# Kernel tuning notes

Measured on AMD Instinct MI355X. Metric: run time of the kernel, lower is better.

## Reference

```python
import math
import jax, jax.numpy as jnp
from jax import lax

D_MODEL = 1024
BATCH = 32
SEQ = 256
DEPTH = 4
DEC_BATCH = 8
DEC_SEQ = 4096
PAST_LEN = 256

GRID_W = 64
N_EVEN = (DEPTH + 1) // 2
N_ODD = DEPTH // 2
A_WIDTH = D_MODEL // 2
A_GROUPS = 4
A_CH = A_WIDTH // A_GROUPS
CHUNK = 128
B_WIDTH = D_MODEL // 2
HYENA_ORDER = 2
FILTER_BANDS = 16
FILTER_EMB = 2 * FILTER_BANDS + 1
FILTER_HIDDEN = 64
IN_EVEN = 2 * A_WIDTH + (HYENA_ORDER + 1) * B_WIDTH
MIX_EVEN = A_WIDTH + B_WIDTH
MLA_HEADS = 8
Q_RANK = D_MODEL // 2
KV_RANK = D_MODEL // 4
NOPE_DIM = 128
ROPE_DIM = 64
V_DIM = 128
QK_DIM = NOPE_DIM + ROPE_DIM
ROPE_BASE = 10000.0
Q_BLOCK = 128
D_FF = ((8 * D_MODEL // 3 + 127) // 128) * 128
EPS = 1e-6


def rmsnorm(x, g):
    xf = x.astype(jnp.float32)
    y = xf * lax.rsqrt(jnp.mean(xf * xf, axis=-1, keepdims=True) + EPS)
    return (y * g.astype(jnp.float32)).astype(x.dtype)


def dwconv3(x, w, b):
    xp = jnp.pad(x, ((0, 0), (1, 1), (0, 0)))
    return xp[:, :-2] * w[0] + xp[:, 1:-1] * w[1] + xp[:, 2:] * w[2] + b


def adaln(cond, w, b):
    m = jax.nn.silu(cond) @ w + b
    return jnp.split(m[:, None, :], 6, axis=-1)


def axial_rope(x, seq_len):
    rows = seq_len // GRID_W
    row = jnp.repeat(jnp.arange(rows), GRID_W)
    col = jnp.tile(jnp.arange(GRID_W), rows)
    half = ROPE_DIM // 2
    inv = 1.0 / (ROPE_BASE ** (jnp.arange(0, half, 2, dtype=jnp.float32) / half))

    def rot(xa, pos):
        ang = pos.astype(jnp.float32)[:, None] * inv[None]
        cos = jnp.cos(ang)[None, :, None, :]
        sin = jnp.sin(ang)[None, :, None, :]
        x1, x2 = jnp.split(xa.astype(jnp.float32), 2, axis=-1)
        return jnp.concatenate([x1 * cos - x2 * sin, x2 * cos + x1 * sin], axis=-1)

    xr, xc = jnp.split(x, 2, axis=-1)
    return jnp.concatenate([rot(xr, row), rot(xc, col)], axis=-1).astype(x.dtype)


def rope_heads(x, seq_len):
    return jnp.concatenate([x[..., :NOPE_DIM], axial_rope(x[..., NOPE_DIM:], seq_len)], axis=-1)


def hyena_filters(L, w1, b1, w2, b2, w3, freq, decay):
    f32 = jnp.float32
    t = jnp.arange(L, dtype=f32)
    tn = t / L
    bands = jnp.arange(1, FILTER_BANDS + 1, dtype=f32)
    ang = (2.0 * math.pi) * tn[:, None] * bands[None]
    z = jnp.concatenate([tn[:, None], jnp.sin(ang), jnp.cos(ang)], axis=-1)
    fr = freq.astype(f32)
    h = jnp.sin(fr * (z @ w1.astype(f32) + b1.astype(f32)))
    h = jnp.sin(fr * (h @ w2.astype(f32) + b2.astype(f32)))
    h = (h @ w3.astype(f32)).reshape(L, HYENA_ORDER, B_WIDTH)
    dist = jnp.abs(t - L // 2) / L
    h = h * jnp.exp(-jnp.abs(decay.astype(f32))[None] * dist[:, None, None])
    return h / (jnp.sum(jnp.abs(h), axis=0, keepdims=True) + EPS)


def long_conv(u, h, d):
    L = u.shape[1]
    n = 2 * L
    y = jnp.fft.irfft(jnp.fft.rfft(u, n=n, axis=1) * jnp.fft.rfft(h, n=n, axis=0)[None], n=n, axis=1)
    return y[:, L // 2: L // 2 + L] + u * d.astype(jnp.float32)


def even_mixer(h, P, i):
    B, L, _ = h.shape
    p = h @ P['mix_w_in'][i]
    u, v = jnp.split(jax.nn.gelu(p[..., :2 * A_WIDTH]), 2, axis=-1)
    v = v.reshape(B, L // CHUNK, CHUNK, A_GROUPS, A_CH)
    s = jnp.einsum('gpq,bnqgc->bnpgc', P['sgu_w'][i], v) + P['sgu_b'][i].T[None, None, :, :, None]
    a_out = u * s.reshape(B, L, A_WIDTH)
    xb = dwconv3(p[..., 2 * A_WIDTH:], P['hy_conv_w'][i], P['hy_conv_b'][i]).astype(jnp.float32)
    vb, x1, x2 = jnp.split(xb, 3, axis=-1)
    filt = hyena_filters(L, P['hy_f_w1'][i], P['hy_f_b1'][i], P['hy_f_w2'][i], P['hy_f_b2'][i],
                         P['hy_f_w3'][i], P['hy_f_freq'][i], P['hy_decay'][i])
    d = P['hy_d'][i]
    z = x1 * long_conv(vb, filt[:, 0], d[0])
    z = x2 * long_conv(z, filt[:, 1], d[1])
    return jnp.concatenate([a_out, z.astype(h.dtype)], axis=-1) @ P['mix_w_out'][i]


def mla_queries(h, P, j):
    B, L, _ = h.shape
    q = (rmsnorm(h @ P['mla_w_dq'][j], P['mla_q_norm'][j]) @ P['mla_w_uq'][j]).reshape(B, L, MLA_HEADS, QK_DIM)
    return rmsnorm(q, P['mla_q_head_norm'][j])


def mla_compress(h, P, j):
    dkv = h @ P['mla_w_dkv'][j]
    return rmsnorm(dkv[..., :KV_RANK], P['mla_kv_norm'][j]), dkv[..., KV_RANK:]


def mla_expand(ckv, krope, P, j):
    B, L, _ = ckv.shape
    kv = (ckv @ P['mla_w_ukv'][j]).reshape(B, L, MLA_HEADS, NOPE_DIM + V_DIM)
    k = jnp.concatenate([kv[..., :NOPE_DIM],
                         jnp.broadcast_to(krope[:, :, None, :], (B, L, MLA_HEADS, ROPE_DIM))], axis=-1)
    return rmsnorm(k, P['mla_k_head_norm'][j]), kv[..., NOPE_DIM:]


def block_attention(q, k, v):
    B, Lq, H, Dk = q.shape
    nb = Lq // Q_BLOCK
    scale = 1.0 / math.sqrt(Dk)
    qb = q.reshape(B, nb, Q_BLOCK, H, Dk).transpose(1, 0, 2, 3, 4)

    def one(qblk):
        s = jnp.einsum('bqhd,bkhd->bhqk', qblk, k).astype(jnp.float32) * scale
        pr = jax.nn.softmax(s, axis=-1)
        return jnp.einsum('bhqk,bkhd->bqhd', pr.astype(v.dtype), v)

    out = lax.map(one, qb)
    return out.transpose(1, 0, 2, 3, 4).reshape(B, Lq, H * v.shape[-1])


def conv_ffn(h, P, l):
    up = dwconv3(h @ P['ffn_w_up'][l], P['ffn_conv_w'][l], P['ffn_conv_b'][l])
    g, u = jnp.split(up, 2, axis=-1)
    return (jax.nn.silu(g) * u) @ P['ffn_w_down'][l]


def trunk(x, cond, P, ctx_cache):
    B, L, _ = x.shape
    latent = ctx_cache is not None
    new_ckv = []
    new_kr = []
    for l in range(DEPTH):
        sh1, sc1, g1, sh2, sc2, g2 = adaln(cond, P['ada_w'][l], P['ada_b'][l])
        h = rmsnorm(x, P['norm_g'][l, 0]) * (1.0 + sc1) + sh1
        if l % 2 == 0:
            out = even_mixer(h, P, l // 2)
        else:
            j = l // 2
            q = mla_queries(h, P, j)
            ckv, kr = mla_compress(h, P, j)
            k, v = mla_expand(ckv, kr, P, j)
            if latent:
                q = rope_heads(q, L)
                k = rope_heads(k, L)
                kc, vc = mla_expand(ctx_cache[0][:, j], ctx_cache[1][:, j], P, j)
                k = jnp.concatenate([k, kc], axis=1)
                v = jnp.concatenate([v, vc], axis=1)
            else:
                new_ckv.append(ckv)
                new_kr.append(kr)
            out = block_attention(q, k, v) @ P['mla_w_o'][j]
        x = x + g1 * out
        h = rmsnorm(x, P['norm_g'][l, 1]) * (1.0 + sc2) + sh2
        x = x + g2 * conv_ffn(h, P, l)
    return x, new_ckv, new_kr


def setup_inputs(seed: int = 0) -> dict:
    key = jax.random.key(seed)
    ks = iter(jax.random.split(key, 64))

    def nrm(shape, scale):
        return jax.random.normal(next(ks), shape, jnp.float32) * scale

    def gain(shape):
        return 1.0 + nrm(shape, 0.05)

    D = D_MODEL
    return {
        'x_prompt': nrm((BATCH, SEQ, D), 1.0),
        'x_sample': nrm((DEC_BATCH, DEC_SEQ, D), 1.0),
        'cache_ckv': nrm((DEC_BATCH, N_ODD, PAST_LEN, KV_RANK), 1.0),
        'cache_krope': nrm((DEC_BATCH, N_ODD, PAST_LEN, ROPE_DIM), 1.0),
        'c': nrm((DEC_BATCH, D), 1.0),
        'c_ctx': nrm((D,), 1.0),
        'ada_w': nrm((DEPTH, D, 6 * D), 0.5 * D ** -0.5),
        'ada_b': nrm((DEPTH, 6 * D), 0.02),
        'norm_g': gain((DEPTH, 2, D)),
        'mix_w_in': nrm((N_EVEN, D, IN_EVEN), D ** -0.5),
        'sgu_w': nrm((N_EVEN, A_GROUPS, CHUNK, CHUNK), CHUNK ** -0.5),
        'sgu_b': nrm((N_EVEN, A_GROUPS, CHUNK), 0.02),
        'hy_conv_w': nrm((N_EVEN, 3, (HYENA_ORDER + 1) * B_WIDTH), 3 ** -0.5),
        'hy_conv_b': nrm((N_EVEN, (HYENA_ORDER + 1) * B_WIDTH), 0.02),
        'hy_f_w1': nrm((N_EVEN, FILTER_EMB, FILTER_HIDDEN), FILTER_EMB ** -0.5),
        'hy_f_b1': nrm((N_EVEN, FILTER_HIDDEN), 0.02),
        'hy_f_w2': nrm((N_EVEN, FILTER_HIDDEN, FILTER_HIDDEN), FILTER_HIDDEN ** -0.5),
        'hy_f_b2': nrm((N_EVEN, FILTER_HIDDEN), 0.02),
        'hy_f_w3': nrm((N_EVEN, FILTER_HIDDEN, HYENA_ORDER * B_WIDTH), FILTER_HIDDEN ** -0.5),
        'hy_f_freq': 1.0 + nrm((N_EVEN, FILTER_HIDDEN), 0.1),
        'hy_decay': jax.random.uniform(next(ks), (N_EVEN, HYENA_ORDER, B_WIDTH), jnp.float32, 3.0, 15.0),
        'hy_d': nrm((N_EVEN, HYENA_ORDER, B_WIDTH), 0.1),
        'mix_w_out': nrm((N_EVEN, MIX_EVEN, D), MIX_EVEN ** -0.5),
        'mla_w_dq': nrm((N_ODD, D, Q_RANK), D ** -0.5),
        'mla_q_norm': gain((N_ODD, Q_RANK)),
        'mla_w_uq': nrm((N_ODD, Q_RANK, MLA_HEADS * QK_DIM), Q_RANK ** -0.5),
        'mla_w_dkv': nrm((N_ODD, D, KV_RANK + ROPE_DIM), D ** -0.5),
        'mla_kv_norm': gain((N_ODD, KV_RANK)),
        'mla_w_ukv': nrm((N_ODD, KV_RANK, MLA_HEADS * (NOPE_DIM + V_DIM)), KV_RANK ** -0.5),
        'mla_q_head_norm': gain((N_ODD, QK_DIM)),
        'mla_k_head_norm': gain((N_ODD, QK_DIM)),
        'mla_w_o': nrm((N_ODD, MLA_HEADS * V_DIM, D), (MLA_HEADS * V_DIM) ** -0.5),
        'ffn_w_up': nrm((DEPTH, D, 2 * D_FF), D ** -0.5),
        'ffn_conv_w': nrm((DEPTH, 3, 2 * D_FF), 3 ** -0.5),
        'ffn_conv_b': nrm((DEPTH, 2 * D_FF), 0.02),
        'ffn_w_down': nrm((DEPTH, D_FF, D), D_FF ** -0.5),
    }


def reference(x_prompt, x_sample, cache_ckv, cache_krope, c, c_ctx,
              ada_w, ada_b, norm_g,
              mix_w_in, sgu_w, sgu_b, hy_conv_w, hy_conv_b,
              hy_f_w1, hy_f_b1, hy_f_w2, hy_f_b2, hy_f_w3, hy_f_freq, hy_decay, hy_d, mix_w_out,
              mla_w_dq, mla_q_norm, mla_w_uq, mla_w_dkv, mla_kv_norm, mla_w_ukv,
              mla_q_head_norm, mla_k_head_norm, mla_w_o,
              ffn_w_up, ffn_conv_w, ffn_conv_b, ffn_w_down):
    P = {
        'ada_w': ada_w, 'ada_b': ada_b, 'norm_g': norm_g,
        'mix_w_in': mix_w_in, 'sgu_w': sgu_w, 'sgu_b': sgu_b,
        'hy_conv_w': hy_conv_w, 'hy_conv_b': hy_conv_b,
        'hy_f_w1': hy_f_w1, 'hy_f_b1': hy_f_b1, 'hy_f_w2': hy_f_w2, 'hy_f_b2': hy_f_b2,
        'hy_f_w3': hy_f_w3, 'hy_f_freq': hy_f_freq, 'hy_decay': hy_decay, 'hy_d': hy_d,
        'mix_w_out': mix_w_out,
        'mla_w_dq': mla_w_dq, 'mla_q_norm': mla_q_norm, 'mla_w_uq': mla_w_uq,
        'mla_w_dkv': mla_w_dkv, 'mla_kv_norm': mla_kv_norm, 'mla_w_ukv': mla_w_ukv,
        'mla_q_head_norm': mla_q_head_norm, 'mla_k_head_norm': mla_k_head_norm, 'mla_w_o': mla_w_o,
        'ffn_w_up': ffn_w_up, 'ffn_conv_w': ffn_conv_w, 'ffn_conv_b': ffn_conv_b, 'ffn_w_down': ffn_w_down,
    }
    y_prompt, ckv_list, kr_list = trunk(x_prompt, c_ctx[None, :], P, None)
    new_cache_ckv = jnp.stack(ckv_list, axis=1)
    new_cache_krope = jnp.stack(kr_list, axis=1)
# ... rest of the reference not shown
```

## Files before the change

### kernel.hip

```cpp
#include <hip/hip_runtime.h>
#include <hip/hip_cooperative_groups.h>
#include <cstdio>
namespace cg = cooperative_groups;

typedef unsigned short u16;
using bf16x8 = __attribute__((ext_vector_type(8))) short;
using f32x4 = __attribute__((ext_vector_type(4))) float;
using f32x16 = __attribute__((ext_vector_type(16))) float;
#define DI __device__ __forceinline__

constexpr int T = 40960;
constexpr int TP = 8192;
constexpr int TK = 43008;
constexpr float EPS = 1e-6f;
constexpr size_t LDS_BYTES = 139264;

constexpr size_t OFF_WMIXIN = 0;
constexpr size_t OFF_WMIXOUT = OFF_WMIXIN + (size_t)2 * 2560 * 1024 * 2;
constexpr size_t OFF_WDQKV = OFF_WMIXOUT + (size_t)2 * 1024 * 1024 * 2;
constexpr size_t OFF_WUQ = OFF_WDQKV + (size_t)2 * 1024 * 1024 * 2;
constexpr size_t OFF_WUKV = OFF_WUQ + (size_t)2 * 1536 * 512 * 2;
constexpr size_t OFF_WO = OFF_WUKV + (size_t)2 * 2048 * 256 * 2;
constexpr size_t OFF_WSGU = OFF_WO + (size_t)2 * 1024 * 1024 * 2;
constexpr size_t OFF_WUP = OFF_WSGU + (size_t)2 * 4 * 128 * 128 * 2;
// ... 685 lines not shown
  u16* MIX = (u16*)(p.ws() + OFF_B + B_MIX);
  const float* sb = p.in(11) + i * 512;
  for (int u = blockIdx.x; u < 640; u += gridDim.x) {
    const int g = u / 160, tm = u % 160;
    auto epi = [=](int m, int n, f32x4 v, uint2 uu) {
      const int chunk = m >> 7, c = m & 127;
      const int t = chunk * 128 + n;
      const float bias = sb[g * 128 + n];
      u16* dst = MIX + (size_t)t * 1024 + g * 128 + c;
      *(uint2*)dst = pack4(lo16(uu.x) * (v[0] + bias), hi16(uu.x) * (v[1] + bias), lo16(uu.y) * (v[2] + bias), hi16(uu.y) * (v[3] + bias));
    };
    auto pre = [=](int m, int n) { return *(const uint2*)(MIX + (size_t)((m >> 7) * 128 + n) * 1024 + g * 128 + (m & 127)); };
    gemm_tile<false>(VT + (size_t)g * 320 * 128 * 128, 128, W + (size_t)g * 16384, 128, 128, tm * 256, 0, smem, epi, pre);
  }
}

DI size_t prt_off(int kind, int b, int cp) {
  return kind ? (size_t)(TP + b * 4096) * 1536 + (size_t)cp * 4096 : (size_t)(b * 256) * 1536 + (size_t)cp * 256;
}
DI size_t zt_off(int kind, int b, int c) {
  return kind ? (size_t)(TP + b * 4096) * 512 + (size_t)c * 4096 : (size_t)(b * 256) * 512 + (size_t)c * 256;
}
DI void phase_conv(const PV& p, int i, int ord, char* smem) {
  const int tid = TIDX(), lane = tid & 63, wid = tid >> 6;
  const u16* PRT = (const u16*)(p.ws() + OFF_B + B_PRT);
  const u16* FILT = (const u16*)(p.ws() + OFF_FILT);
  const u16* Z1 = (const u16*)(p.ws() + OFF_A + A_Z1);
  u16* ZO = (u16*)(p.ws() + OFF_A + (ord ? A_Z2 : A_Z1));
  const float* cw = p.in(12) + (size_t)i * 3 * 1536;
  const float* cb = p.in(13) + (size_t)i * 1536;
  u16* hc = (u16*)smem;
  char* Ub = smem + 68096;
  for (int u = blockIdx.x; u < 1024; u += gridDim.x) {
    const int kind = u < 512 ? 1 : 0, c = u & 511;
    const int L = kind ? 4096 : 256, NB = kind ? 8 : 32, LB = L >> 6, DD = L >> 7;
    const int US = (L + 8) * 2;
    const size_t fbase = ((size_t)(i * 2 + ord) * 512 + c) * 4352 + (kind ? 256 : 0);
    __syncthreads();
    {
      u16* tmp = (u16*)Ub;
      for (int idx = tid; idx < (L >> 3); idx += 512) *(uint4*)(tmp + idx * 8) = *(const uint4*)(FILT + fbase + idx * 8);
      __syncthreads();
      for (int idx = tid; idx < 8 * (L + 136); idx += 512) {
        const int cpy = idx / (L + 136), m = idx - cpy * (L + 136);
        const int x = L + 63 - m - cpy;
        hc[cpy * 4256 + m] = (x >= 0 && x < L) ? tmp[x] : (u16)0;
      }
      __syncthreads();
    }
    {
      const int ncr = L >> 3, total = NB * ncr;
      const float w0 = cw[c], w1 = cw[1536 + c], w2 = cw[3072 + c], bb = cb[c];
      for (int id = tid; id < total; id += 512) {
        const int b = id / ncr, t = (id - b * ncr) * 8;
        uint4 o;
        if (ord == 0) {
          const u16* src = PRT + prt_off(kind, b, c) + t;
          const uint4 raw = *(const uint4*)src;
          float e[10];
          e[0] = t > 0 ? bf2f(src[-1]) : 0.f;
          e[9] = t + 8 < L ? bf2f(src[8]) : 0.f;
          e[1] = lo16(raw.x); e[2] = hi16(raw.x); e[3] = lo16(raw.y); e[4] = hi16(raw.y);
          e[5] = lo16(raw.z); e[6] = hi16(raw.z); e[7] = lo16(raw.w); e[8] = hi16(raw.w);
          float r[8];
#pragma unroll
          for (int k = 0; k < 8; ++k) r[k] = w0 * e[k] + w1 * e[k + 1] + w2 * e[k + 2] + bb;
          o.x = pack2(r[0], r[1]); o.y = pack2(r[2], r[3]); o.z = pack2(r[4], r[5]); o.w = pack2(r[6], r[7]);
        } else {
          o = *(const uint4*)(Z1 + zt_off(kind, b, c) + t);
        }
        *(uint4*)(Ub + b * US + t * 2) = o;
      }
    }
    __syncthreads();
    const int ncols = LB * NB;
    if (wid * 64 < ncols) {
      const int il = lane & 31, q = lane >> 5;
      int t1c[2], bc[2];
#pragma unroll
      for (int nt = 0; nt < 2; ++nt) { const int col = wid * 64 + nt * 32 + il; t1c[nt] = col / NB; bc[nt] = col % NB; }
      const int t1lo = (wid * 64) / NB, t1hi = (wid * 64 + 63) / NB;
      const int dlo = max(-DD, t1lo - (LB - 1)), dhi = min(DD, t1hi);
      const int cpy = 7 - (il & 7);
      const char* abase = (const char*)hc + cpy * 8512 + 2 * (L / 2 + 63 - il - cpy + 8 * q);
      f32x16 acc[2][2];
#pragma unroll
      for (int a = 0; a < 2; ++a)
#pragma unroll
        for (int b = 0; b < 2; ++b)
#pragma unroll
          for (int r = 0; r < 16; ++r) acc[a][b][r] = 0.f;
      for (int d = dlo; d <= dhi; ++d) {
        bf16x8 bfr[2][4];
#pragma unroll
        for (int nt = 0; nt < 2; ++nt) {
          const int s1 = t1c[nt] - d;
          const bool valid = s1 >= 0 && s1 < LB;
          const char* bp = Ub + bc[nt] * US + ((valid ? s1 : 0) * 64 + 8 * q) * 2;
#pragma unroll
          for (int ks = 0; ks < 4; ++ks) {
            bf16x8 v = *(const bf16x8*)(bp + ks * 32);
            if (!valid) v = bf16x8{0, 0, 0, 0, 0, 0, 0, 0};
            bfr[nt][ks] = v;
          }
        }
#pragma unroll
        for (int mt = 0; mt < 2; ++mt)
#pragma unroll
          for (int ks = 0; ks < 4; ++ks) {
            const bf16x8 af = *(const bf16x8*)(abase + 2 * (-64 * d - 32 * mt + 16 * ks));
#pragma unroll
            for (int nt = 0; nt < 2; ++nt) acc[mt][nt] = __builtin_amdgcn_mfma_f32_32x32x16_bf16(af, bfr[nt][ks], acc[mt][nt], 0, 0, 0);
          }
      }
      const float dsk = p.in(21)[(i * 2 + ord) * 512 + c];
      const int gc = 512 * (ord + 1) + c;
      const float w0 = cw[gc], w1 = cw[1536 + gc], w2 = cw[3072 + gc], bb = cb[gc];
#pragma unroll
      for (int nt = 0; nt < 2; ++nt) {
        const int b = bc[nt];
        const u16* xrow = PRT + prt_off(kind, b, gc);
        u16* orow = ZO + zt_off(kind, b, c);
#pragma unroll
        for (int mt = 0; mt < 2; ++mt)
#pragma unroll
          for (int g = 0; g < 4; ++g) {
            const int t = 64 * t1c[nt] + mt * 32 + 8 * g + 4 * q;
            const uint2 uu = *(const uint2*)(Ub + b * US + t * 2);
            const uint2 xx = *(const uint2*)(xrow + t);
            const float em = t > 0 ? bf2f(xrow[t - 1]) : 0.f;
            const float ep = t + 4 < L ? bf2f(xrow[t + 4]) : 0.f;
            const float e0 = lo16(xx.x), e1 = hi16(xx.x), e2 = lo16(xx.y), e3 = hi16(xx.y);
            const float x0 = w0 * em + w1 * e0 + w2 * e1 + bb;
            const float x1 = w0 * e0 + w1 * e1 + w2 * e2 + bb;
            const float x2 = w0 * e1 + w1 * e2 + w2 * e3 + bb;
            const float x3 = w0 * e2 + w1 * e3 + w2 * ep + bb;
            const float y0 = acc[mt][nt][4 * g + 0] + lo16(uu.x) * dsk;
            const float y1 = acc[mt][nt][4 * g + 1] + hi16(uu.x) * dsk;
            const float y2 = acc[mt][nt][4 * g + 2] + lo16(uu.y) * dsk;
            const float y3 = acc[mt][nt][4 * g + 3] + hi16(uu.y) * dsk;
            *(uint2*)(orow + t) = pack4(x0 * y0, x1 * y1, x2 * y2, x3 * y3);
          }
      }
    }
  }
  __syncthreads();
}

DI void phase_ztrans(const PV& p, char* smem) {
  const int tid = TIDX();
  const u16* Z2 = (const u16*)(p.ws() + OFF_A + A_Z2);
  u16* MIX = (u16*)(p.ws() + OFF_B + B_MIX);
  u16* tl = (u16*)smem;
  for (int u = blockIdx.x; u < 640 * 8; u += gridDim.x) {
    const int tt0 = (u >> 3) * 64, c0 = (u & 7) * 64;
    const int kind = tt0 >= TP ? 1 : 0;
    const int b = kind ? (tt0 - TP) >> 12 : tt0 >> 8;
    const int tl0 = kind ? (tt0 - TP) & 4095 : tt0 & 255;
    __syncthreads();
    { const int c = tid >> 3, ch = tid & 7;
      *(uint4*)(tl + c * 72 + ch * 8) = *(const uint4*)(Z2 + zt_off(kind, b, c0 + c) + tl0 + ch * 8); }
    __syncthreads();
    { const int tr = tid >> 3, cc = (tid & 7) * 8;
      uint4 o;
      o.x = (unsigned)tl[(cc + 0) * 72 + tr] | ((unsigned)tl[(cc + 1) * 72 + tr] << 16);
      o.y = (unsigned)tl[(cc + 2) * 72 + tr] | ((unsigned)tl[(cc + 3) * 72 + tr] << 16);
      o.z = (unsigned)tl[(cc + 4) * 72 + tr] | ((unsigned)tl[(cc + 5) * 72 + tr] << 16);
      o.w = (unsigned)tl[(cc + 6) * 72 + tr] | ((unsigned)tl[(cc + 7) * 72 + tr] << 16);
      *(uint4*)(MIX + (size_t)(tt0 + tr) * 1024 + 512 + c0 + cc) = o; }
  }
  __syncthreads();
}

struct EpiResid {
  float* X; const float* x0; const float* x1; const float* gate; int lx;
  DI void operator()(const f32x4 (&acc)[2][2][4][2], int pm, int pn, int wr, int wc, int fr, int fq) const {
    const int rowt = pm * 256, col0 = pn * 256 + wc * 32 + 4 * fq;
    const float* gr = gate + (size_t)condrow(rowt) * 6144 + col0;
    const float* xb = lx == 0 ? (rowt < TP ? x0 + (size_t)rowt * 1024 : x1 + (size_t)(rowt - TP) * 1024) : X + (size_t)rowt * 1024;
    float4 g[2][2];
#pragma unroll
    for (int bj = 0; bj < 2; ++bj)
#pragma unroll
      for (int n = 0; n < 2; ++n) g[bj][n] = *(const float4*)(gr + bj * 128 + n * 16);
#pragma unroll
    for (int ai = 0; ai < 2; ++ai)
#pragma unroll
      for (int mh = 0; mh < 2; ++mh) {
        float4 xo[2][2][2];
#pragma unroll
        for (int mm = 0; mm < 2; ++mm)
#pragma unroll
          for (int bj = 0; bj < 2; ++bj)
#pragma unroll
            for (int n = 0; n < 2; ++n)
              xo[mm][bj][n] = *(const float4*)(xb + (size_t)(wr * 64 + fr + ai * 128 + (2 * mh + mm) * 16) * 1024 + col0 + bj * 128 + n * 16);
#pragma unroll
        for (int mm = 0; mm < 2; ++mm)
#pragma unroll
          for (int bj = 0; bj < 2; ++bj)
#pragma unroll
            for (int n = 0; n < 2; ++n) {
              const f32x4 v = acc[ai][bj][2 * mh + mm][n];
              const float4 x = xo[mm][bj][n], gg = g[bj][n];
              float4 o; o.x = x.x + gg.x * v[0]; o.y = x.y + gg.y * v[1]; o.z = x.z + gg.z * v[2]; o.w = x.w + gg.w * v[3];
              *(float4*)(X + (size_t)(rowt + wr * 64 + fr + ai * 128 + (2 * mh + mm) * 16) * 1024 + col0 + bj * 128 + n * 16) = o;
            }
      }
  }
};
struct EpiResidHalf {
  float* X; const float* x0; const float* x1; const float* gate; int lx;
  DI void operator()(const f32x4 (&acc)[2][4][2], int pm, int pn, int nh, int wr, int wc, int fr, int fq) const {
    const int rowt = pm * 256, col0 = pn * 256 + nh * 128 + wc * 32 + 4 * fq;
    const float* gr = gate + (size_t)condrow(rowt) * 6144 + col0;
    const float* xb = lx == 0 ? (rowt < TP ? x0 + (size_t)rowt * 1024 : x1 + (size_t)(rowt - TP) * 1024) : X + (size_t)rowt * 1024;
    float4 g[2];
#pragma unroll
    for (int n = 0; n < 2; ++n) g[n] = *(const float4*)(gr + n * 16);
#pragma unroll
    for (int ai = 0; ai < 2; ++ai) {
      float4 xo[4][2];
#pragma unroll
      for (int m = 0; m < 4; ++m)
#pragma unroll
        for (int n = 0; n < 2; ++n) xo[m][n] = *(const float4*)(xb + (size_t)(wr * 64 + fr + ai * 128 + m * 16) * 1024 + col0 + n * 16);
#pragma unroll
      for (int m = 0; m < 4; ++m)
#pragma unroll
        for (int n = 0; n < 2; ++n) {
          const f32x4 v = acc[ai][m][n];
          const float4 x = xo[m][n], gg = g[n];
          float4 o; o.x = x.x + gg.x * v[0]; o.y = x.y + gg.y * v[1]; o.z = x.z + gg.z * v[2]; o.w = x.w + gg.w * v[3];
          *(float4*)(X + (size_t)(rowt + wr * 64 + fr + ai * 128 + m * 16) * 1024 + col0 + n * 16) = o;
        }
    }
  }
};
struct ResidSched2 {
  int c;
  DI void init() { c = blockIdx.x; }
  DI bool next(int i, int& pm, int& pn) const {
    if (gridDim.x == 256) {
      const int st = (c & 7) + 8 * i;
      if (st >= 16) return false;
      pm = st * 8 + ((c >> 3) & 7); pn = c >> 6; return true;
    }
    const int L = i * (int)gridDim.x + c; if (L >= 640) return false; pm = L >> 2; pn = L & 3; return true;
  }
};
DI void phase_resid_gemm(const PV& p, int l, int lx, const u16* A, int K, const u16* W, int goff, char* smem) {
  EpiResid E;
  E.X = p.out(); E.x0 = p.in(0); E.x1 = p.in(1); E.gate = (const float*)(p.ws() + OFF_MOD) + (size_t)l * 9 * 6144 + goff; E.lx = lx;
  ResidSched2 S; S.init();
  if (K == 2816) gemm8<true>(smem, A, W, K, S, E);
  else gemm8<false>(smem, A, W, K, S, E);
  if (gridDim.x == 256) {
    EpiResidHalf EH; EH.X = E.X; EH.x0 = E.x0; EH.x1 = E.x1; EH.gate = E.gate; EH.lx = lx;
    const int xcd = blockIdx.x & 7, slot = blockIdx.x >> 3;
    const int st = 16 + (xcd >> 1), ti = (xcd & 1) * 16 + (slot >> 1), nh = slot & 1;
    const int pm = st * 8 + (ti & 7), pn = ti >> 3;
    if (K == 2816) gemm_half<true>(smem, A, W, K, pm, pn, nh, EH);
    else gemm_half<false>(smem, A, W, K, pm, pn, nh, EH);
  }
}

DI void phase_dqkv(const PV& p, int j, char* smem) {
  const u16* H = (const u16*)(p.ws() + OFF_A + A_H);
  const u16* W = (const u16*)(p.ws() + OFF_WDQKV) + (size_t)j * 1024 * 1024;
  u16* DQKV = (u16*)(p.ws() + OFF_B + B_DQKV);
  u16* KR = (u16*)(p.ws() + OFF_KR);
  float* okr = p.out() + 46137344;
  auto epi = [=](int m, int n, f32x4 v) {
    if (n < 832) {
      const uint2 pk = pack4(v[0], v[1], v[2], v[3]);
      *(uint2*)(DQKV + (size_t)m * 896 + n) = pk;
      if (n >= 768) {
        const int e = n - 768;
        *(uint2*)(KR + (size_t)m * 64 + e) = pk;
        if (m < TP) {
          float4 o; o.x = v[0]; o.y = v[1]; o.z = v[2]; o.w = v[3];
          *(float4*)(okr + ((size_t)((m >> 8) * 2 + j) * 256 + (m & 255)) * 64 + e) = o;
        }
      }
    }
  };
  gemm8_job<160, 4, 4, 8, 4, 32, 1>(smem, H, W, 1024, epi);
}

DI void phase_mla_norms(const PV& p, int j) {
  const int tid_ = TIDX(); const int lane = tid_ & 63, wid = tid_ >> 6;
  const u16* DQKV = (const u16*)(p.ws() + OFF_B + B_DQKV);
  u16* QN = (u16*)(p.ws() + OFF_A + A_QN);
  u16* CKV = (u16*)(p.ws() + OFF_A + A_CKV);
  u16* KR = (u16*)(p.ws() + OFF_KR);
  float* ockv = p.out() + 41943040;
  const float* qn = p.in(24) + j * 512;
  const float* kvn = p.in(27) + j * 256;
  for (int t = blockIdx.x * 8 + wid; t < TK; t += gridDim.x * 8) {
    if (t < T) {
      const u16* row = DQKV + (size_t)t * 896;
      const uint4 a = *(const uint4*)(row + lane * 8);
      float q[8] = {lo16(a.x), hi16(a.x), lo16(a.y), hi16(a.y), lo16(a.z), hi16(a.z), lo16(a.w), hi16(a.w)};
      float ss = 0.f;
#pragma unroll
      for (int k = 0; k < 8; ++k) ss += q[k] * q[k];
      ss = wave_sum(ss, lane);
      const float r = rsqrtf(ss * (1.f / 512.f) + EPS);
      const float4 g0 = *(const float4*)(qn + lane * 8), g1 = *(const float4*)(qn + lane * 8 + 4);
      uint4 o;
      o.x = pack2(q[0] * r * g0.x, q[1] * r * g0.y); o.y = pack2(q[2] * r * g0.z, q[3] * r * g0.w);
      o.z = pack2(q[4] * r * g1.x, q[5] * r * g1.y); o.w = pack2(q[6] * r * g1.z, q[7] * r * g1.w);
      *(uint4*)(QN + (size_t)t * 512 + lane * 8) = o;
      const uint2 b = *(const uint2*)(row + 512 + lane * 4);
      float kv[4] = {lo16(b.x), hi16(b.x), lo16(b.y), hi16(b.y)};
      float s2 = kv[0] * kv[0] + kv[1] * kv[1] + kv[2] * kv[2] + kv[3] * kv[3];
      s2 = wave_sum(s2, lane);
      const float r2 = rsqrtf(s2 * (1.f / 256.f) + EPS);
      const float4 g2 = *(const float4*)(kvn + lane * 4);
      float4 o2; o2.x = kv[0] * r2 * g2.x; o2.y = kv[1] * r2 * g2.y; o2.z = kv[2] * r2 * g2.z; o2.w = kv[3] * r2 * g2.w;
      *(uint2*)(CKV + (size_t)t * 256 + lane * 4) = pack4(o2.x, o2.y, o2.z, o2.w);
      if (t < TP) *(float4*)(ockv + ((size_t)((t >> 8) * 2 + j) * 256 + (t & 255)) * 256 + lane * 4) = o2;
// ... 56 lines not shown
  auto epiq = [=](int m, int n, f32x4 v) { *(uint2*)(Q + (size_t)m * 1536 + n) = pack4(v[0], v[1], v[2], v[3]); };
  gemm8_job<160, 6, 4, 8, 4, 16, 2>(smem, QN, WQ, 512, epiq);
  EpiKV E; E.Kb = Kb; E.Vt = Vt;
  TileSched<168, 8, 8, 8, 4, 32, 1> S; S.init();
  gemm8(smem, CKV, WKV, 256, S, E);
}

DI void phase_finalize(const PV& p, int j) {
  const int tid_ = TIDX(); const int lane = tid_ & 63, wid = tid_ >> 6;
  const int h = lane >> 3, l8 = lane & 7;
  u16* Q = (u16*)(p.ws() + OFF_B + B_Q);
  u16* Kb = (u16*)(p.ws() + OFF_B + B_K);
  const u16* KR = (const u16*)(p.ws() + OFF_KR);
  const float2* ROPE = (const float2*)(p.ws() + OFF_ROPE);
  const float* qhn = p.in(29) + j * 192;
  const float* khn = p.in(30) + j * 192;
  const float QSCALE = 1.4426950408889634f * 0.07216878364870322f;
  const int stride = gridDim.x * 8;
  for (int u0 = blockIdx.x * 8 + wid; u0 < T + TK; u0 += 2 * stride) {
    uint4 raw[2][3];
    u16* basep[2];
#pragma unroll
    for (int w = 0; w < 2; ++w) {
      const int u = u0 + w * stride;
      if (u < T + TK) {
        const bool isq = u < T;
        const int t = isq ? u : u - T;
        u16* base = isq ? Q + (size_t)t * 1536 + h * 192 : Kb + ((size_t)t * 8 + h) * 192;
        basep[w] = base;
#pragma unroll
        for (int k = 0; k < 3; ++k) {
          const u16* src = (!isq && k == 2) ? KR + (size_t)t * 64 + 8 * l8 : base + 8 * (l8 + 8 * k);
          raw[w][k] = *(const uint4*)src;
        }
      }
    }
#pragma unroll
    for (int w = 0; w < 2; ++w) {
      const int u = u0 + w * stride;
      if (u < T + TK) {
        const bool isq = u < T;
        const int t = isq ? u : u - T;
        const float* hn = isq ? qhn : khn;
        float v[3][8];
#pragma unroll
        for (int k = 0; k < 3; ++k) {
          const uint4 a = raw[w][k];
          v[k][0] = lo16(a.x); v[k][1] = hi16(a.x); v[k][2] = lo16(a.y); v[k][3] = hi16(a.y);
          v[k][4] = lo16(a.z); v[k][5] = hi16(a.z); v[k][6] = lo16(a.w); v[k][7] = hi16(a.w);
        }
        float ss = 0.f;
#pragma unroll
        for (int k = 0; k < 3; ++k)
#pragma unroll
          for (int e = 0; e < 8; ++e) ss += v[k][e] * v[k][e];
        ss += shx<1>(ss, lane); ss += shx<2>(ss, lane); ss += shx<4>(ss, lane);
        const float r = rsqrtf(ss * (1.f / 192.f) + EPS);
#pragma unroll
        for (int k = 0; k < 3; ++k) {
          const float4 g0 = *(const float4*)(hn + 8 * (l8 + 8 * k)), g1 = *(const float4*)(hn + 8 * (l8 + 8 * k) + 4);
          v[k][0] *= r * g0.x; v[k][1] *= r * g0.y; v[k][2] *= r * g0.z; v[k][3] *= r * g0.w;
          v[k][4] *= r * g1.x; v[k][5] *= r * g1.y; v[k][6] *= r * g1.z; v[k][7] *= r * g1.w;
        }
        if (t >= TP && t < T) {
          const int tl = (t - TP) & 4095;
          const int pos = l8 < 4 ? (tl >> 6) : (tl & 63);
          const float4* rp = (const float4*)(ROPE + pos * 16 + (l8 & 1) * 8);
          const float4 c01 = rp[0], c23 = rp[1], c45 = rp[2], c67 = rp[3];
          const float cs[8] = {c01.x, c01.z, c23.x, c23.z, c45.x, c45.z, c67.x, c67.z};
          const float sn[8] = {c01.y, c01.w, c23.y, c23.w, c45.y, c45.w, c67.y, c67.w};
#pragma unroll
          for (int e = 0; e < 8; ++e) {
            const float x = v[2][e];
            const float partner = shx<2>(x, lane);
            v[2][e] = (l8 & 2) ? x * cs[e] + partner * sn[e] : x * cs[e] - partner * sn[e];
          }
        }
        const float sc = isq ? QSCALE : 1.f;
#pragma unroll
        for (int k = 0; k < 3; ++k) {
          uint4 o;
          o.x = pack2(v[k][0] * sc, v[k][1] * sc); o.y = pack2(v[k][2] * sc, v[k][3] * sc);
          o.z = pack2(v[k][4] * sc, v[k][5] * sc); o.w = pack2(v[k][6] * sc, v[k][7] * sc);
          *(uint4*)(basep[w] + 8 * (l8 + 8 * k)) = o;
        }
      }
    }
  }
}

DI void attn_item(const PV& p, int kind, int seq, int h, int q0, char* smem) {
  const int tid = TIDX(), lane = tid & 63, wid = tid >> 6;
  const int il = lane & 31, hh = lane >> 5;
  const u16* Q = (const u16*)(p.ws() + OFF_B + B_Q);
  const u16* Kb = (const u16*)(p.ws() + OFF_B + B_K);
  const u16* Vt = (const u16*)(p.ws() + OFF_B + B_V);
  u16* O = (u16*)(p.ws() + OFF_A + A_O);
  const int Lk = kind ? 4352 : 256, nkt = Lk >> 6;
  const u16* vbase = Vt + (kind ? VT_SAMPLE_OFF + (size_t)(seq * 8 + h) * 128 * 4352 : (size_t)(seq * 8 + h) * 128 * 256);
  const int tq = q0 + wid * 32 + il;
  bf16x8 qf[12];
#pragma unroll
  for (int ks = 0; ks < 12; ++ks) qf[ks] = *(const bf16x8*)(Q + ((size_t)tq * 8 + h) * 192 + 16 * ks + 8 * hh);
  f32x16 oacc[4];
#pragma unroll
  for (int a = 0; a < 4; ++a)
#pragma unroll
    for (int r = 0; r < 16; ++r) oacc[a][r] = 0.f;
  float mrun = -INFINITY, lrun = 0.f;
  const int sw = (il >> 1) & 7;
  int ko[4], vob[4];
#pragma unroll
  for (int a = 0; a < 4; ++a) ko[a] = il * 384 + (((2 * a + hh) ^ sw) << 4);
#pragma unroll
  for (int c = 0; c < 4; ++c) vob[c] = il * 128 + (((2 * c + hh) ^ sw) << 4);
  LAS unsigned char* lds = (LAS unsigned char*)smem;
  unsigned kso[3], vso[2];
#pragma unroll
  for (int i = 0; i < 3; ++i) {
    const int id = tid + 512 * i, r = id / 24, pc = id - r * 24;
    const int ch = (pc & ~7) | ((pc & 7) ^ ((r >> 1) & 7));
    kso[i] = (unsigned)(r * 3072 + ch * 16);
  }
#pragma unroll
  for (int i = 0; i < 2; ++i) {
    const int id = tid + 512 * i, dd = id >> 3, pc = id & 7;
    const int ch = pc ^ ((dd >> 1) & 7);
    vso[i] = (unsigned)(dd * Lk * 2 + ch * 16);
  }
  const unsigned ldst = (unsigned)(tid >> 6) * 1024u;
#define ATT_STAGE(kt_, s_)                                                                                      \
  {                                                                                                            \
    const int k0_ = (kt_) * 64;                                                                                \
    const int rowbase_ = kind ? (k0_ < 4096 ? TP + seq * 4096 + k0_ : T + seq * 256 + (k0_ - 4096)) : seq * 256 + k0_; \
    const char* kg_ = (const char*)(Kb + ((size_t)rowbase_ * 8 + h) * 192);                                     \
    const char* vg_ = (const char*)(vbase + k0_);                                                              \
    _Pragma("unroll") for (int i_ = 0; i_ < 3; ++i_)                                                           \
      __builtin_amdgcn_global_load_lds((const unsigned*)(kg_ + kso[i_]), (LAS unsigned*)(lds + (s_) * 40960 + ldst + i_ * 8192), 16, 0, 0); \
    _Pragma("unroll") for (int i_ = 0; i_ < 2; ++i_)                                                           \
      __builtin_amdgcn_global_load_lds((const unsigned*)(vg_ + vso[i_]), (LAS unsigned*)(lds + (s_) * 40960 + 24576 + ldst + i_ * 8192), 16, 0, 0); \
  }
  __syncthreads();
  ATT_STAGE(0, 0)
  asm volatile("s_waitcnt vmcnt(0)" ::: "memory");
  __syncthreads();
  for (int kt = 0; kt < nkt; ++kt) {
    const bool more = kt + 1 < nkt;
    if (more) ATT_STAGE(kt + 1, (kt + 1) & 1)
    const char* Ks = smem + (kt & 1) * 40960;
    const char* Vs = Ks + 24576;
    f32x16 s2[2];
    __builtin_amdgcn_s_setprio(1);
#pragma unroll
    for (int st = 0; st < 2; ++st) {
#pragma unroll
      for (int r = 0; r < 16; ++r) s2[st][r] = 0.f;
#pragma unroll
      for (int ks = 0; ks < 12; ++ks) {
        const bf16x8 kf = *(const bf16x8*)(Ks + ko[ks & 3] + st * 12288 + (ks >> 2) * 128);
        s2[st] = __builtin_amdgcn_mfma_f32_32x32x16_bf16(kf, qf[ks], s2[st], 0, 0, 0);
      }
    }
    __builtin_amdgcn_s_setprio(0);
    {
      float pmax = s2[0][0];
#pragma unroll
      for (int r = 1; r < 16; ++r) pmax = fmaxf(pmax, s2[0][r]);
#pragma unroll
      for (int r = 0; r < 16; ++r) pmax = fmaxf(pmax, s2[1][r]);
      { auto rr = __builtin_amdgcn_permlane32_swap(__float_as_uint(pmax), __float_as_uint(pmax), false, false);
        pmax = fmaxf(__uint_as_float(rr[0]), __uint_as_float(rr[1])); }
      if (!__all(pmax - mrun <= 11.541560327f)) {
        const float mn = fmaxf(mrun, pmax);
        const float alpha = __builtin_amdgcn_exp2f(mrun - mn);
        mrun = mn;
        lrun *= alpha;
#pragma unroll
        for (int a = 0; a < 4; ++a)
#pragma unroll
          for (int r = 0; r < 16; ++r) oacc[a][r] *= alpha;
      }
      float psum = 0.f;
#pragma unroll
      for (int st = 0; st < 2; ++st)
#pragma unroll
        for (int r = 0; r < 16; ++r) { const float pv = __builtin_amdgcn_exp2f(s2[st][r] - mrun); s2[st][r] = pv; psum += pv; }
      lrun += psum;
    }
    __builtin_amdgcn_s_setprio(1);
#pragma unroll
    for (int st = 0; st < 2; ++st)
#pragma unroll
      for (int sb = 0; sb < 2; ++sb) {
        union { bf16x8 v; unsigned w[4]; } pb;
#pragma unroll
        for (int w = 0; w < 4; ++w) pb.w[w] = pack2(s2[st][8 * sb + 2 * w], s2[st][8 * sb + 2 * w + 1]);
#pragma unroll
        for (int dt = 0; dt < 4; ++dt) {
          const bf16x8 vf = *(const bf16x8*)(Vs + vob[2 * st + sb] + dt * 4096);
          oacc[dt] = __builtin_amdgcn_mfma_f32_32x32x16_bf16(vf, pb.v, oacc[dt], 0, 0, 0);
        }
      }
    __builtin_amdgcn_s_setprio(0);
    asm volatile("s_waitcnt vmcnt(0)" ::: "memory");
    __syncthreads();
  }
#undef ATT_STAGE
  float ltot;
  { auto rr = __builtin_amdgcn_permlane32_swap(__float_as_uint(lrun), __float_as_uint(lrun), false, false); ltot = __uint_as_float(rr[0]) + __uint_as_float(rr[1]); }
  const float inv = 1.f / ltot;
#pragma unroll
  for (int dt = 0; dt < 4; ++dt)
#pragma unroll
    for (int g = 0; g < 4; ++g) {
      const int d = dt * 32 + 8 * g + 4 * hh;
      *(uint2*)(O + (size_t)tq * 1024 + h * 128 + d) =
          pack4(oacc[dt][4 * g] * inv, oacc[dt][4 * g + 1] * inv, oacc[dt][4 * g + 2] * inv, oacc[dt][4 * g + 3] * inv);
    }
}
DI void phase_attention(const PV& p, char* smem) {
  const bool xmap = gridDim.x == 256;
  const int Gq = opaque_i((int)gridDim.x);
  const int nit = xmap ? 5 : (1280 + Gq - 1) / Gq;
#pragma unroll 1
  for (int r = 0; r < nit; ++r) {
    int kind, seq, h, q0;
    if (xmap) {
      if (r < 4) {
        const int xcd = blockIdx.x & 7, slot = blockIdx.x >> 3;
        const int pair = xcd + 8 * (2 * r + (slot >> 4)), qb = slot & 15;
        kind = 1; seq = pair >> 3; h = pair & 7; q0 = TP + seq * 4096 + qb * 256;
      } else {
        kind = 0; seq = blockIdx.x >> 3; h = blockIdx.x & 7; q0 = seq * 256;
      }
    } else {
      const int it = blockIdx.x + r * gridDim.x;
      if (it >= 1280) break;
      if (it < 1024) { const int pair = it >> 4, qb = it & 15; kind = 1; seq = pair >> 3; h = pair & 7; q0 = TP + seq * 4096 + qb * 256; }
      else { const int i2 = it - 1024; kind = 0; seq = i2 >> 3; h = i2 & 7; q0 = seq * 256; }
    }
    attn_item(p, kind, seq, h, q0, smem);
  }
  __syncthreads();
}

DI size_t act_blk(int t, int a) { return (size_t)(t >> 8) * (256 * 2816) + (size_t)(a >> 6) * (256 * 64) + (size_t)((t & 255) * 64 + (a & 63)); }
DI float dpp_ror1(float x) { return __int_as_float(__builtin_amdgcn_update_dpp(0, __float_as_int(x), 0x121, 0xf, 0xf, false)); }
DI float dpp_ror15(float x) { return __int_as_float(__builtin_amdgcn_update_dpp(0, __float_as_int(x), 0x12F, 0xf, 0xf, false)); }
struct EpiFFN {
  u16* ACT; u16* EDGE; const float* cw; const float* cb;
  DI void operator()(const f32x4 (&acc)[2][2][4][2], int pm, int pn, int wr, int wc, int fr, int fq) const {
#pragma unroll
    for (int n = 0; n < 2; ++n) {
      const int a = pn * 128 + wc * 32 + n * 16 + fq * 4;
      const float4 w0g = *(const float4*)(cw + a), w1g = *(const float4*)(cw + 5632 + a), w2g = *(const float4*)(cw + 11264 + a), bg = *(const float4*)(cb + a);
      const float4 w0u = *(const float4*)(cw + 2816 + a), w1u = *(const float4*)(cw + 5632 + 2816 + a), w2u = *(const float4*)(cw + 11264 + 2816 + a), bu = *(const float4*)(cb + 2816 + a);
#pragma unroll
      for (int ai = 0; ai < 2; ++ai) {
        const int rbase = pm * 256 + ai * 128 + wr * 64;
        const size_t erow = (size_t)(rbase >> 6) * 4;
#pragma unroll
        for (int m = 0; m < 4; ++m) {
          const int mp = m > 0 ? m - 1 : 0, mn = m < 3 ? m + 1 : 3;
          float o[4];
#define FFN_ONE(J, C)                                                                                         \
          {                                                                                                   \
            const float g = acc[ai][0][m][n][J], u = acc[ai][1][m][n][J];                                     \
            const float gpv = m > 0 ? acc[ai][0][mp][n][J] : 0.f, gnx = m < 3 ? acc[ai][0][mn][n][J] : 0.f;   \
            const float upv = m > 0 ? acc[ai][1][mp][n][J] : 0.f, unx = m < 3 ? acc[ai][1][mn][n][J] : 0.f;   \
            const float gp = dpp_ror1(fr == 15 ? gpv : g), gn = dpp_ror15(fr == 0 ? gnx : g);                \
            const float up = dpp_ror1(fr == 15 ? upv : u), un = dpp_ror15(fr == 0 ? unx : u);                \
            const float cg = w0g.C * gp + w1g.C * g + w2g.C * gn + bg.C;                                      \
            const float cu = w0u.C * up + w1u.C * u + w2u.C * un + bu.C;                                      \
            o[J] = silu(cg) * cu;                                                                             \
          }
          FFN_ONE(0, x) FFN_ONE(1, y) FFN_ONE(2, z) FFN_ONE(3, w)
#undef FFN_ONE
          *(uint2*)(ACT + act_blk(rbase + m * 16 + fr, a)) = pack4(o[0], o[1], o[2], o[3]);
          if ((m == 0 && fr < 2) || (m == 3 && fr >= 14)) {
            const int ri = m == 0 ? fr : fr - 12;
            u16* e = EDGE + (erow + ri) * 5632 + pn * 256 + wc * 32 + n * 16 + fq * 4;
            *(uint2*)e = pack4(acc[ai][0][m][n][0], acc[ai][0][m][n][1], acc[ai][0][m][n][2], acc[ai][0][m][n][3]);
            *(uint2*)(e + 128) = pack4(acc[ai][1][m][n][0], acc[ai][1][m][n][1], acc[ai][1][m][n][2], acc[ai][1][m][n][3]);
          }
        }
      }
    }
  }
};
DI void phase_ffn_up(const PV& p, int l, char* smem) {
  EpiFFN E;
  E.ACT = (u16*)(p.ws() + OFF_B + B_ACT); E.EDGE = (u16*)(p.ws() + OFF_EDGE);
  E.cw = p.in(33) + (size_t)l * 3 * 5632; E.cb = p.in(34) + (size_t)l * 5632;
  TileSched<160, 22, 16, 8, 4, 16, 2> S; S.init();
  gemm8(smem, (const u16*)(p.ws() + OFF_A + A_H), (const u16*)(p.ws() + OFF_WUP), 1024, S, E);
}
DI void phase_ffn_fix(const PV& p, int l) {
  const u16* EDGE = (const u16*)(p.ws() + OFF_EDGE);
  u16* ACT = (u16*)(p.ws() + OFF_B + B_ACT);
  const float* cw = p.in(33) + (size_t)l * 3 * 5632;
  const float* cb = p.in(34) + (size_t)l * 5632;
  const long gtid = (long)blockIdx.x * blockDim.x + TIDX(), gsz = (long)gridDim.x * blockDim.x;
  for (long idx = gtid; idx < (long)640 * 2 * 2816; idx += gsz) {
    const int a = (int)(idx % 2816), rr = (int)(idx / 2816), which = rr & 1, sidx = rr >> 1;
    const int t = sidx * 64 + (which ? 63 : 0);
    const int tb = which ? t + 1 : t;
    const bool seqb = tb < TP ? (tb & 255) == 0 : ((tb - TP) & 4095) == 0;
    if (seqb) continue;
    const int pc = (a >> 7) * 256 + (a & 127);
    const u16 *pr, *cu, *nx;
    if (which == 0) { pr = EDGE + ((size_t)(sidx - 1) * 4 + 3) * 5632; cu = EDGE + ((size_t)sidx * 4 + 0) * 5632; nx = EDGE + ((size_t)sidx * 4 + 1) * 5632; }
    else { pr = EDGE + ((size_t)sidx * 4 + 2) * 5632; cu = EDGE + ((size_t)sidx * 4 + 3) * 5632; nx = EDGE + ((size_t)(sidx + 1) * 4 + 0) * 5632; }
    const float g = cw[a] * bf2f(pr[pc]) + cw[5632 + a] * bf2f(cu[pc]) + cw[11264 + a] * bf2f(nx[pc]) + cb[a];
    const float uu = cw[2816 + a] * bf2f(pr[pc + 128]) + cw[5632 + 2816 + a] * bf2f(cu[pc + 128]) + cw[11264 + 2816 + a] * bf2f(nx[pc + 128]) + cb[2816 + a];
    ACT[act_blk(t, a)] = f2bf(silu(g) * uu);
  }
}

#ifndef PH
#define RUN(k, ...) __VA_ARGS__
#else
#define RUN(k, ...) if (PH == k) { __VA_ARGS__ }
#endif
extern "C" __global__ void __launch_bounds__(512) fwd_megakernel(Params kp) {
  extern __shared__ __attribute__((aligned(16))) char smem[];
  cg::grid_group grid = cg::this_grid();
  if (TIDX() == 0) {
    unsigned long long* t = (unsigned long long*)(smem + PARM_OFF);
#pragma unroll
    for (int k = 0; k < 36; ++k) t[k] = (unsigned long long)kp.in[k];
    t[36] = (unsigned long long)kp.out; t[37] = (unsigned long long)kp.ws;
  }
  __syncthreads();
  PV p; p.smem = smem;
  unsigned* bar = (unsigned*)(p.ws() + OFF_BAR);
  if (TIDX() == 0) { *(unsigned*)(smem + PARM_OFF + 512) = 0u; *(unsigned*)(smem + PARM_OFF + 516) = 0u; }
  __syncthreads();
  const XcdBarrier xb = xcd_barrier_post(bar, (volatile LASB unsigned*)(smem + PARM_OFF + 512));
  RUN(0, phase_prep(p, smem);)
  grid.sync();
  RUN(1, phase_filters(p, smem);)
  for (int l = 0; l < 4; ++l) {
    const int i = l >> 1;
    RUN(2, phase_norm(p, l, 0, l);)
    RUN(0, if (l > 0) { int base = 0; convert_ffn_weights(p, l, smem, base); })
    xcd_barrier(xb);
    if ((l & 1) == 0) {
      RUN(3, phase_mix_in(p, i, smem);)
      xcd_barrier(xb);
      RUN(4, phase_sgu(p, i, smem);)
      RUN(5, phase_conv(p, i, 0, smem);)
      xcd_barrier(xb);
      RUN(5, phase_conv(p, i, 1, smem);)
      xcd_barrier(xb);
      RUN(6, phase_ztrans(p, smem);)
      xcd_barrier(xb);
      RUN(7, phase_resid_gemm(p, l, l, (const u16*)(p.ws() + OFF_B + B_MIX), 1024, (const u16*)(p.ws() + OFF_WMIXOUT) + (size_t)i * 1024 * 1024, 2048, smem);)
      xcd_barrier(xb);
    } else {
      RUN(8, phase_dqkv(p, i, smem);)
      xcd_barrier(xb);
      RUN(9, phase_mla_norms(p, i);)
      xcd_barrier(xb);
      RUN(10, phase_uq_ukv(p, i, smem);)
      xcd_barrier(xb);
      RUN(11, phase_finalize(p, i);)
      xcd_barrier(xb);
      RUN(12, phase_attention(p, smem);)
      xcd_barrier(xb);
      RUN(7, phase_resid_gemm(p, l, l, (const u16*)(p.ws() + OFF_A + A_O), 1024, (const u16*)(p.ws() + OFF_WO) + (size_t)i * 1024 * 1024, 2048, smem);)
      xcd_barrier(xb);
    }
    RUN(2, phase_norm(p, l, 1, 1);)
    xcd_barrier(xb);
    RUN(13, phase_ffn_up(p, l, smem);)
    xcd_barrier(xb);
    RUN(14, phase_ffn_fix(p, l);)
    xcd_barrier(xb);
    RUN(7, phase_resid_gemm(p, l, 1, (const u16*)(p.ws() + OFF_B + B_ACT), 2816, (const u16*)(p.ws() + OFF_WDOWN), 5120, smem);)
    xcd_barrier(xb);
  }
}

extern "C" void kernel_launch(void* const* d_in, const int* in_sizes, int n_in,
                              void* d_out, int out_size, void* d_ws, size_t ws_size,
                              hipStream_t stream) {
  static int grid_blocks = 0;
  if (!grid_blocks) {
    int dev = 0, cus = 0, per_cu = 0;
    (void)hipGetDevice(&dev);
    (void)hipDeviceGetAttribute(&cus, hipDeviceAttributeMultiprocessorCount, dev);
    (void)hipFuncSetAttribute((const void*)fwd_megakernel, hipFuncAttributeMaxDynamicSharedMemorySize, (int)LDS_BYTES);
    (void)hipOccupancyMaxActiveBlocksPerMultiprocessor(&per_cu, fwd_megakernel, 512, LDS_BYTES);
    if (per_cu < 1) per_cu = 1;
    if (per_cu > 1) per_cu = 1;
    grid_blocks = cus * per_cu;
  }
  if (ws_size < WS_NEED) fprintf(stderr, "workspace too small: %zu < %zu\n", ws_size, (size_t)WS_NEED);
  Params p{};
  for (int i = 0; i < 36; ++i) p.in[i] = (const float*)d_in[i];
  p.out = (float*)d_out;
  p.ws = (char*)d_ws;
  (void)hipMemsetAsync((char*)d_ws + OFF_BAR, 0, 16384, stream);
  void* args[] = {&p};
  hipError_t e = hipLaunchCooperativeKernel((void*)fwd_megakernel, dim3(grid_blocks), dim3(512), args, LDS_BYTES, stream);
  if (e != hipSuccess) fprintf(stderr, "cooperative launch failed: %s (grid %d)\n", hipGetErrorString(e), grid_blocks);
}
```

Before: 8.297 ms.

## Batch ztrans tiles, interleave attention QK MFMAs, vectorise ffn_fix edge pass

The Z transpose phase now handles four 64-channel tiles per block iteration, issuing four global loads before any LDS store to raise memory-level parallelism. The attention score loop swaps its loop nest so the two independent MFMA accumulator chains alternate, which hides MFMA dependency latency. The FFN edge fix-up processes four channels per thread with vector loads and a packed store, assuming act_blk keeps four consecutive channels contiguous. These are three unrelated small changes; the larger LDS footprint and extra registers could affect occupancy.

```diff
diff --git a/kernel.hip b/kernel.hip
--- a/kernel.hip
+++ b/kernel.hip
@@ -861,22 +861,30 @@
   const u16* Z2 = (const u16*)(p.ws() + OFF_A + A_Z2);
   u16* MIX = (u16*)(p.ws() + OFF_B + B_MIX);
   u16* tl = (u16*)smem;
-  for (int u = blockIdx.x; u < 640 * 8; u += gridDim.x) {
-    const int tt0 = (u >> 3) * 64, c0 = (u & 7) * 64;
+  for (int u4 = blockIdx.x * 4; u4 < 640 * 8; u4 += gridDim.x * 4) {
+    const int tt0 = (u4 >> 3) * 64;
     const int kind = tt0 >= TP ? 1 : 0;
     const int b = kind ? (tt0 - TP) >> 12 : tt0 >> 8;
     const int tl0 = kind ? (tt0 - TP) & 4095 : tt0 & 255;
     __syncthreads();
     { const int c = tid >> 3, ch = tid & 7;
-      *(uint4*)(tl + c * 72 + ch * 8) = *(const uint4*)(Z2 + zt_off(kind, b, c0 + c) + tl0 + ch * 8); }
+      uint4 v[4];
+#pragma unroll
+      for (int w = 0; w < 4; ++w) v[w] = *(const uint4*)(Z2 + zt_off(kind, b, ((u4 + w) & 7) * 64 + c) + tl0 + ch * 8);
+#pragma unroll
+      for (int w = 0; w < 4; ++w) *(uint4*)(tl + w * 4608 + c * 72 + ch * 8) = v[w]; }
     __syncthreads();
     { const int tr = tid >> 3, cc = (tid & 7) * 8;
-      uint4 o;
-      o.x = (unsigned)tl[(cc + 0) * 72 + tr] | ((unsigned)tl[(cc + 1) * 72 + tr] << 16);
-      o.y = (unsigned)tl[(cc + 2) * 72 + tr] | ((unsigned)tl[(cc + 3) * 72 + tr] << 16);
-      o.z = (unsigned)tl[(cc + 4) * 72 + tr] | ((unsigned)tl[(cc + 5) * 72 + tr] << 16);
-      o.w = (unsigned)tl[(cc + 6) * 72 + tr] | ((unsigned)tl[(cc + 7) * 72 + tr] << 16);
-      *(uint4*)(MIX + (size_t)(tt0 + tr) * 1024 + 512 + c0 + cc) = o; }
+#pragma unroll
+      for (int w = 0; w < 4; ++w) {
+        const u16* tw = tl + w * 4608;
+        uint4 o;
+        o.x = (unsigned)tw[(cc + 0) * 72 + tr] | ((unsigned)tw[(cc + 1) * 72 + tr] << 16);
+        o.y = (unsigned)tw[(cc + 2) * 72 + tr] | ((unsigned)tw[(cc + 3) * 72 + tr] << 16);
+        o.z = (unsigned)tw[(cc + 4) * 72 + tr] | ((unsigned)tw[(cc + 5) * 72 + tr] << 16);
+        o.w = (unsigned)tw[(cc + 6) * 72 + tr] | ((unsigned)tw[(cc + 7) * 72 + tr] << 16);
+        *(uint4*)(MIX + (size_t)(tt0 + tr) * 1024 + 512 + ((u4 + w) & 7) * 64 + cc) = o;
+      } }
   }
   __syncthreads();
 }
@@ -1239,15 +1247,16 @@
     f32x16 s2[2];
     __builtin_amdgcn_s_setprio(1);
 #pragma unroll
-    for (int st = 0; st < 2; ++st) {
+    for (int st = 0; st < 2; ++st)
 #pragma unroll
       for (int r = 0; r < 16; ++r) s2[st][r] = 0.f;
 #pragma unroll
-      for (int ks = 0; ks < 12; ++ks) {
+    for (int ks = 0; ks < 12; ++ks)
+#pragma unroll
+      for (int st = 0; st < 2; ++st) {
         const bf16x8 kf = *(const bf16x8*)(Ks + ko[ks & 3] + st * 12288 + (ks >> 2) * 128);
         s2[st] = __builtin_amdgcn_mfma_f32_32x32x16_bf16(kf, qf[ks], s2[st], 0, 0, 0);
       }
-    }
     __builtin_amdgcn_s_setprio(0);
     {
       float pmax = s2[0][0];
@@ -1388,8 +1397,8 @@
   const float* cw = p.in(33) + (size_t)l * 3 * 5632;
   const float* cb = p.in(34) + (size_t)l * 5632;
   const long gtid = (long)blockIdx.x * blockDim.x + TIDX(), gsz = (long)gridDim.x * blockDim.x;
-  for (long idx = gtid; idx < (long)640 * 2 * 2816; idx += gsz) {
-    const int a = (int)(idx % 2816), rr = (int)(idx / 2816), which = rr & 1, sidx = rr >> 1;
+  for (long idx = gtid; idx < (long)640 * 2 * 704; idx += gsz) {
+    const int a = (int)(idx % 704) * 4, rr = (int)(idx / 704), which = rr & 1, sidx = rr >> 1;
     const int t = sidx * 64 + (which ? 63 : 0);
     const int tb = which ? t + 1 : t;
     const bool seqb = tb < TP ? (tb & 255) == 0 : ((tb - TP) & 4095) == 0;
@@ -1398,9 +1407,15 @@
     const u16 *pr, *cu, *nx;
     if (which == 0) { pr = EDGE + ((size_t)(sidx - 1) * 4 + 3) * 5632; cu = EDGE + ((size_t)sidx * 4 + 0) * 5632; nx = EDGE + ((size_t)sidx * 4 + 1) * 5632; }
     else { pr = EDGE + ((size_t)sidx * 4 + 2) * 5632; cu = EDGE + ((size_t)sidx * 4 + 3) * 5632; nx = EDGE + ((size_t)(sidx + 1) * 4 + 0) * 5632; }
-    const float g = cw[a] * bf2f(pr[pc]) + cw[5632 + a] * bf2f(cu[pc]) + cw[11264 + a] * bf2f(nx[pc]) + cb[a];
-    const float uu = cw[2816 + a] * bf2f(pr[pc + 128]) + cw[5632 + 2816 + a] * bf2f(cu[pc + 128]) + cw[11264 + 2816 + a] * bf2f(nx[pc + 128]) + cb[2816 + a];
-    ACT[act_blk(t, a)] = f2bf(silu(g) * uu);
+    const uint2 gp = *(const uint2*)(pr + pc), gc = *(const uint2*)(cu + pc), gn = *(const uint2*)(nx + pc);
+    const uint2 up = *(const uint2*)(pr + pc + 128), uc = *(const uint2*)(cu + pc + 128), un = *(const uint2*)(nx + pc + 128);
+    const float4 w0g = *(const float4*)(cw + a), w1g = *(const float4*)(cw + 5632 + a), w2g = *(const float4*)(cw + 11264 + a), bg = *(const float4*)(cb + a);
+    const float4 w0u = *(const float4*)(cw + 2816 + a), w1u = *(const float4*)(cw + 5632 + 2816 + a), w2u = *(const float4*)(cw + 11264 + 2816 + a), bu = *(const float4*)(cb + 2816 + a);
+    const float g0 = w0g.x * lo16(gp.x) + w1g.x * lo16(gc.x) + w2g.x * lo16(gn.x) + bg.x, u0 = w0u.x * lo16(up.x) + w1u.x * lo16(uc.x) + w2u.x * lo16(un.x) + bu.x;
+    const float g1 = w0g.y * hi16(gp.x) + w1g.y * hi16(gc.x) + w2g.y * hi16(gn.x) + bg.y, u1 = w0u.y * hi16(up.x) + w1u.y * hi16(uc.x) + w2u.y * hi16(un.x) + bu.y;
+    const float g2 = w0g.z * lo16(gp.y) + w1g.z * lo16(gc.y) + w2g.z * lo16(gn.y) + bg.z, u2 = w0u.z * lo16(up.y) + w1u.z * lo16(uc.y) + w2u.z * lo16(un.y) + bu.z;
+    const float g3 = w0g.w * hi16(gp.y) + w1g.w * hi16(gc.y) + w2g.w * hi16(gn.y) + bg.w, u3 = w0u.w * hi16(up.y) + w1u.w * hi16(uc.y) + w2u.w * hi16(un.y) + bu.w;
+    *(uint2*)(ACT + act_blk(t, a)) = pack4(silu(g0) * u0, silu(g1) * u1, silu(g2) * u2, silu(g3) * u3);
   }
 }
 
```

Result: no change. 8.267 ms (-0.4%).
